# Performance work log

Measured on AMD Instinct MI355X. Metric: run time of the kernel, lower is better.

Reference implementation:

```python
"""Hybrid bidirectional encoder trunk: DEPTH layers of [half-step SwiGLU FFN] -> [parallel gated merge of three token mixers: bidirectional HGRN2 recurrence, gated short conv, 2-D neighbourhood attention] -> [half-step SwiGLU FFN], then a final RMSNorm.
The same parameters are applied to two request groups:
  x_prompt (BATCH, SEQ, D_MODEL)         -> y_prompt (BATCH, SEQ, D_MODEL)
  x_sample (DEC_BATCH, DEC_SEQ, D_MODEL) -> y_sample (DEC_BATCH, DEC_SEQ, D_MODEL)
Tokens form a grid with row = t // GRID_W, column = t % GRID_W.
"""
import jax, jax.numpy as jnp
from jax import lax
import numpy as np

D_MODEL = 1024
BATCH = 16
SEQ = 2048
DEPTH = 4
DEC_BATCH = 8
DEC_SEQ = 4096

GRID_W = 64
RMS_EPS = 1e-6
F_FLOOR = 1e-30
MASK_VALUE = -1e30
D_FF = 2816
HG_HEADS = 4
HG_DK = 128
HG_DV = 128
HG_KWIDTH = HG_HEADS * HG_DK
HG_WIDTH = HG_HEADS * HG_DV
HG_CHUNK = 64
CV_GROUPS = 4
CV_GROUP_DIM = 128
CV_WIDTH = CV_GROUPS * CV_GROUP_DIM
CONV_K = 3
NA_HEADS = 8
NA_DH = 64
NA_WIDTH = NA_HEADS * NA_DH
NA_KH = 8
NA_KW = 16
NA_QB = 16
NA_NQB = GRID_W // NA_QB
NA_KBW = NA_QB + NA_KW
NA_SCALE = NA_DH ** -0.5
IN_WIDTHS = (HG_KWIDTH, HG_WIDTH, HG_KWIDTH, HG_KWIDTH, HG_WIDTH,
             CV_WIDTH, CV_WIDTH, CV_WIDTH,
             NA_WIDTH, NA_WIDTH, NA_WIDTH,
             D_MODEL, D_MODEL, D_MODEL)
N_IN = sum(IN_WIDTHS)


def rmsnorm(x, gain):
    x32 = x.astype(jnp.float32)
    y = x32 * lax.rsqrt(jnp.mean(x32 * x32, axis=-1, keepdims=True) + RMS_EPS)
    return (y * gain.astype(jnp.float32)).astype(x.dtype)


def swiglu_ffn(x, norm_g, w_gu, w_down):
    h = rmsnorm(x, norm_g) @ w_gu
    a, b = jnp.split(h, 2, axis=-1)
    return (jax.nn.silu(a) * b) @ w_down


def hgrn2_lower_bounds(lb_logits):
    p = jax.nn.softmax(lb_logits.astype(jnp.float32), axis=1)
    return jnp.cumsum(p, axis=1) - p[:, :1]


def hgrn2_gates(z, lb):
    z32 = z.astype(jnp.float32)
    f = lb + (1.0 - lb) * jax.nn.sigmoid(z32)
    logf = jnp.log(jnp.maximum(f, F_FLOOR))
    k = (1.0 - lb) * jax.nn.sigmoid(-z32)
    return k, logf


def hgrn2_chunk_scan(q, k, v, logf):
    B, T, H, DK = q.shape
    DV = v.shape[-1]
    C = HG_CHUNK
    N = T // C

    def to_chunks(a):
        return a.reshape(B, N, C, H, a.shape[-1]).transpose(1, 0, 3, 2, 4)

    tri = jnp.asarray(np.tril(np.ones((C, C), dtype=bool)))[:, :, None]

    def step(S, inp):
        qc, kc, vc, lc = inp
        b = jnp.cumsum(lc, axis=2)
        o_inter = jnp.einsum('bhtk,bhkv->bhtv', qc * jnp.exp(b), S)
        diff = b[:, :, :, None, :] - b[:, :, None, :, :]
        decay = jnp.where(tri, jnp.exp(jnp.where(tri, diff, 0.0)), 0.0)
        A = jnp.einsum('bhtk,bhtsk->bhts', qc, decay * kc[:, :, None, :, :])
        o_intra = jnp.einsum('bhts,bhsv->bhtv', A, vc)
        b_end = b[:, :, -1, :]
        S = jnp.exp(b_end)[..., None] * S + jnp.einsum(
            'bhsk,bhsv->bhkv', kc * jnp.exp(b_end[:, :, None, :] - b), vc)
        return S, o_inter + o_intra

    S0 = jnp.zeros((B, H, DK, DV), jnp.float32)
    _, o = lax.scan(step, S0, (to_chunks(q), to_chunks(k), to_chunks(v), to_chunks(logf)))
    return o.transpose(1, 0, 3, 2, 4).reshape(B, T, H, DV)


def neighbourhood_attention(q, k, v, rpb):
    B, T, H, dh = q.shape
    rows = T // GRID_W
    kh = min(NA_KH, rows)
    qg = q.reshape(B, rows, NA_NQB, NA_QB, H, dh).transpose(1, 0, 2, 3, 4, 5)
    kg = k.reshape(B, rows, GRID_W, H, dh)
    vg = v.reshape(B, rows, GRID_W, H, dh)
    qcol = np.arange(GRID_W).reshape(NA_NQB, NA_QB)
    kstart = np.clip(np.arange(NA_NQB) * NA_QB - NA_KW // 2, 0, GRID_W - NA_KBW)
    kcol = kstart[:, None] + np.arange(NA_KBW)
    cs = np.clip(qcol - NA_KW // 2, 0, GRID_W - NA_KW)
    col_ok = jnp.asarray((kcol[:, None, :] >= cs[..., None]) & (kcol[:, None, :] < cs[..., None] + NA_KW))
    dc = np.clip(kcol[:, None, :] - qcol[..., None] + NA_KW - 1, 0, 2 * NA_KW - 2)
    rpb_col = rpb.astype(jnp.float32)[:, :, dc]

    def one_row(args):
        r, q_row = args
        rs = jnp.clip(r - kh // 2, 0, rows - kh)
        k_win = lax.dynamic_slice_in_dim(kg, rs, kh, axis=1)[:, :, kcol]
        v_win = lax.dynamic_slice_in_dim(vg, rs, kh, axis=1)[:, :, kcol]
        s = jnp.einsum('bjqhd,bajkhd->bhjqak', q_row, k_win).astype(jnp.float32) * NA_SCALE
        dr = rs + jnp.arange(kh) - r + NA_KH - 1
        bias = jnp.take(rpb_col, dr, axis=1).transpose(0, 2, 3, 1, 4)
        s = jnp.where(col_ok[:, :, None, :], s + bias, MASK_VALUE)
        p = jax.nn.softmax(s, axis=(-2, -1))
        o = jnp.einsum('bhjqak,bajkhd->bjqhd', p.astype(v_win.dtype), v_win)
        return o.reshape(B, GRID_W, H * dh)

    out = lax.map(one_row, (jnp.arange(rows), qg))
    return out.transpose(1, 0, 2, 3).reshape(B, T, H * dh)


def hybrid_mixer(u, layer_lb, w_in, hg_out_norm, w_hg_out, conv_w, conv_b, w_cv_out,
                 na_rpb, w_na_out, w_out):
    B, T, _ = u.shape
    proj = u @ w_in
    splits = np.cumsum(IN_WIDTHS)[:-1].tolist()
    (hq, hi, hzf, hzb, hg, ca, cb, cc, nq, nk, nv, g_hg, g_cv, g_na) = jnp.split(proj, splits, axis=-1)

    q = hq.reshape(B, T, HG_HEADS, HG_DK).astype(jnp.float32)
    v = hi.reshape(B, T, HG_HEADS, HG_DV).astype(jnp.float32)
    k_f, logf_f = hgrn2_gates(hzf.reshape(B, T, HG_HEADS, HG_DK), layer_lb[0].reshape(HG_HEADS, HG_DK))
    k_b, logf_b = hgrn2_gates(hzb.reshape(B, T, HG_HEADS, HG_DK), layer_lb[1].reshape(HG_HEADS, HG_DK))
    flip = lambda a: jnp.flip(a, axis=1)
    o = hgrn2_chunk_scan(q, k_f, v, logf_f) + flip(hgrn2_chunk_scan(flip(q), flip(k_b), flip(v), flip(logf_b)))
    o = o * lax.rsqrt(jnp.mean(o * o, axis=-1, keepdims=True) + RMS_EPS) \
        * hg_out_norm.astype(jnp.float32).reshape(HG_HEADS, HG_DV)
    o = o.reshape(B, T, HG_WIDTH) * jax.nn.silu(hg.astype(jnp.float32))
    y_hg = o.astype(u.dtype) @ w_hg_out

    z = cc * ca
    zc = lax.conv_general_dilated(z, conv_w[:, None, :].astype(z.dtype), window_strides=(1,),
                                  padding=((CONV_K // 2, CONV_K // 2),),
                                  dimension_numbers=('NWC', 'WIO', 'NWC'),
                                  feature_group_count=CV_WIDTH)
    y_cv = (cb * (zc + conv_b)) @ w_cv_out

    o_na = neighbourhood_attention(nq.reshape(B, T, NA_HEADS, NA_DH), nk.reshape(B, T, NA_HEADS, NA_DH),
                                   nv.reshape(B, T, NA_HEADS, NA_DH), na_rpb)
    y_na = o_na @ w_na_out

    m = jax.nn.sigmoid(g_hg) * y_hg + jax.nn.sigmoid(g_cv) * y_cv + jax.nn.sigmoid(g_na) * y_na
    return m @ w_out


def run_trunk(x, ffn1_norm, ffn1_w_gu, ffn1_w_down, mix_norm, w_in, hg_lb_logits, hg_out_norm,
              w_hg_out, conv_w, conv_b, w_cv_out, na_rpb, w_na_out, w_out,
              ffn2_norm, ffn2_w_gu, ffn2_w_down, final_norm):
    lb_all = hgrn2_lower_bounds(hg_lb_logits)
    for l in range(DEPTH):
        x = x + 0.5 * swiglu_ffn(x, ffn1_norm[l], ffn1_w_gu[l], ffn1_w_down[l])
        x = x + hybrid_mixer(rmsnorm(x, mix_norm[l]), lb_all[:, l], w_in[l], hg_out_norm[l], w_hg_out[l],
                             conv_w[l], conv_b[l], w_cv_out[l], na_rpb[l], w_na_out[l], w_out[l])
        x = x + 0.5 * swiglu_ffn(x, ffn2_norm[l], ffn2_w_gu[l], ffn2_w_down[l])
    return rmsnorm(x, final_norm)


def setup_inputs(seed: int = 0) -> dict:
    key = jax.random.key(seed)
    ks = jax.random.split(key, 24)
    nrm = lambda k, shape, scale: jax.random.normal(k, shape, jnp.float32) * scale
    L, D = DEPTH, D_MODEL
    return {
        'x_prompt': nrm(ks[0], (BATCH, SEQ, D), 1.0),
        'x_sample': nrm(ks[1], (DEC_BATCH, DEC_SEQ, D), 1.0),
        'ffn1_norm': 1.0 + nrm(ks[2], (L, D), 0.02),
        'ffn1_w_gu': nrm(ks[3], (L, D, 2 * D_FF), D ** -0.5),
        'ffn1_w_down': nrm(ks[4], (L, D_FF, D), D_FF ** -0.5),
        'mix_norm': 1.0 + nrm(ks[5], (L, D), 0.02),
        'w_in': nrm(ks[6], (L, D, N_IN), D ** -0.5),
        'hg_lb_logits': 1.0 + nrm(ks[7], (2, L, HG_KWIDTH), 0.1),
        'hg_out_norm': 1.0 + nrm(ks[8], (L, HG_WIDTH), 0.02),
        'w_hg_out': nrm(ks[9], (L, HG_WIDTH, D), HG_WIDTH ** -0.5),
        'conv_w': nrm(ks[10], (L, CONV_K, CV_WIDTH), CONV_K ** -0.5),
        'conv_b': nrm(ks[11], (L, CV_WIDTH), 0.01),
        'w_cv_out': nrm(ks[12], (L, CV_WIDTH, D), CV_WIDTH ** -0.5),
        'na_rpb': nrm(ks[13], (L, NA_HEADS, 2 * NA_KH - 1, 2 * NA_KW - 1), 0.1),
        'w_na_out': nrm(ks[14], (L, NA_WIDTH, D), NA_WIDTH ** -0.5),
        'w_out': nrm(ks[15], (L, D, D), D ** -0.5),
        'ffn2_norm': 1.0 + nrm(ks[16], (L, D), 0.02),
        'ffn2_w_gu': nrm(ks[17], (L, D, 2 * D_FF), D ** -0.5),
        'ffn2_w_down': nrm(ks[18], (L, D_FF, D), D_FF ** -0.5),
        'final_norm': 1.0 + nrm(ks[19], (D,), 0.02),
    }


def reference(x_prompt, x_sample, ffn1_norm, ffn1_w_gu, ffn1_w_down, mix_norm, w_in, hg_lb_logits,
              hg_out_norm, w_hg_out, conv_w, conv_b, w_cv_out, na_rpb, w_na_out, w_out,
              ffn2_norm, ffn2_w_gu, ffn2_w_down, final_norm):
    y_prompt = run_trunk(x_prompt, ffn1_norm, ffn1_w_gu, ffn1_w_down, mix_norm, w_in, hg_lb_logits,
                         hg_out_norm, w_hg_out, conv_w, conv_b, w_cv_out, na_rpb, w_na_out, w_out,
                         ffn2_norm, ffn2_w_gu, ffn2_w_down, final_norm)
    y_sample = run_trunk(x_sample, ffn1_norm, ffn1_w_gu, ffn1_w_down, mix_norm, w_in, hg_lb_logits,
                         hg_out_norm, w_hg_out, conv_w, conv_b, w_cv_out, na_rpb, w_na_out, w_out,
                         ffn2_norm, ffn2_w_gu, ffn2_w_down, final_norm)
    return (y_prompt, y_sample)
```

## Files before the change

kernel.hip:

```cpp
#include <hip/hip_runtime.h>
#include <hip/hip_cooperative_groups.h>
#include <cstdio>
#include <cstdint>
namespace cg = cooperative_groups;
#ifndef ONE_LAUNCH
#define ONE_LAUNCH 1
#endif
#ifndef REP_HG
#define REP_HG 1
#endif
#ifndef REP_NA
#define REP_NA 1
#endif
#ifndef REP_SYNC
#define REP_SYNC 1
#endif
#ifndef REP_GEMM
#define REP_GEMM 1
#endif
#ifndef REP_M3
#define REP_M3 1
#endif
namespace pg8 {
#define PG8_LAS __attribute__((address_space(3)))
// ... 244 lines not shown
#undef PG8_SA
#undef PG8_SB
#undef PG8_STAGE
#undef PG8_LDA
#undef PG8_LDB
#undef PG8_MMA
#undef PG8_WAIT_V
#undef PG8_WAIT_L
#undef PG8_BAR
#undef PG8_SCHED
}
}
#define LAS __attribute__((address_space(3)))
typedef unsigned short bf16;
typedef unsigned v4u __attribute__((ext_vector_type(4)));
typedef unsigned v2u __attribute__((ext_vector_type(2)));
typedef short v4i16_t __attribute__((ext_vector_type(4)));
using pg8::f32x4; using pg8::bf16x8; using pg8::cvt_pk_bf16;

constexpr int D = 1024, FF = 2816, NLAYER = 4, TG = 16384, NGROUP = 4, NTHR = 512, NWAVES = 8;
constexpr int PA_LD = 5632, PG_LD = 3072;
constexpr int C_HQ = 0, C_HI = 512, C_HZF = 1024, C_HZB = 1536, C_HG = 2048, C_CA = 2560, C_CB = 3072, C_CC = 3584, C_NQ = 4096, C_NK = 4608, C_NV = 5120;
constexpr size_t MiB = 1u << 20;
constexpr size_t WS_CTL = 0, CTL_BYTES = 1 * MiB, WS_W = 1 * MiB, WS_XB = 221 * MiB, WS_SSQ = 253 * MiB, WS_PA = 254 * MiB, WS_PG = 430 * MiB, WS_O3 = 526 * MiB, WS_OD = 574 * MiB, WS_END = 638 * MiB;
constexpr size_t OFF_GU1 = 0, OFF_D1 = 5767168, OFF_IN = 8650752, OFF_HG = 17563648, OFF_CV = 18087936, OFF_NA = 18612224, OFF_OUT = 19136512, OFF_GU2 = 20185088, OFF_D2 = 25952256, LAYER_EL = 28835840;
constexpr int LDS_BYTES = 147456, LDS_MISC = 147456 - 64;
constexpr int CW_BAR = 4096;

__device__ __forceinline__ unsigned f2bf(float f) { unsigned u = __float_as_uint(f); return (u + 0x7fffu + ((u >> 16) & 1u)) >> 16; }
__device__ __forceinline__ float bf2f(unsigned b) { return __uint_as_float(b << 16); }
__device__ __forceinline__ float bflo(unsigned w) { return __uint_as_float(w << 16); }
__device__ __forceinline__ float bfhi(unsigned w) { return __uint_as_float(w & 0xffff0000u); }
__device__ __forceinline__ float sigm(float v) { return __builtin_amdgcn_rcpf(1.0f + __expf(-v)); }
__device__ __forceinline__ float wave_sum(float v) {
#pragma unroll
    for (int o = 1; o < 64; o <<= 1) v += __shfl_xor(v, o);
    return v;
}

__device__ __forceinline__ void cvt_item(const float* W, int K, int N, bf16* WT, const float* gain, bool permgu, LAS float* scr, int item, int lane) {
    const int nblk = N / 32, kb = item / nblk, nb = item % nblk, k0 = 64 * kb, n0 = 32 * nb;
#pragma unroll 8
    for (int i = 0; i < 32; ++i) { const int kk = 2 * i + (lane >> 5); const float g = gain ? gain[k0 + kk] : 1.0f; scr[kk * 33 + (lane & 31)] = W[(size_t)(k0 + kk) * N + n0 + (lane & 31)] * g; }
    asm volatile("s_waitcnt lgkmcnt(0)" ::: "memory");
    int dn0 = n0;
    if (permgu) { const int half = n0 >= FF ? 1 : 0; const int j = n0 - half * FF; dn0 = (j >> 7) * 256 + half * 128 + (j & 127); }
    const int c = lane & 7;
#pragma unroll
    for (int j = 0; j < 4; ++j) { const int n = (lane >> 3) + 8 * j; const LAS float* s = scr + (8 * c) * 33 + n;
        v4u o; o.x = cvt_pk_bf16(s[0 * 33], s[1 * 33]); o.y = cvt_pk_bf16(s[2 * 33], s[3 * 33]); o.z = cvt_pk_bf16(s[4 * 33], s[5 * 33]); o.w = cvt_pk_bf16(s[6 * 33], s[7 * 33]);
        *(v4u*)(WT + (size_t)(dn0 + n) * K + k0 + 8 * c) = o; }
    asm volatile("s_waitcnt lgkmcnt(0)" ::: "memory");
}

template <int K> __device__ __forceinline__ f32x4 mma_lds(f32x4 acc, const LAS bf16* A, int pa, const LAS bf16* B, int pb, int lane) {
    const int r = lane & 15, q = lane >> 4;
#pragma unroll
    for (int ks = 0; ks < K / 32; ++ks) {
        const bf16x8 a = *(const LAS bf16x8*)(A + r * pa + ks * 32 + q * 8);
        const bf16x8 b = *(const LAS bf16x8*)(B + r * pb + ks * 32 + q * 8);
        acc = __builtin_amdgcn_mfma_f32_16x16x32_bf16(a, b, acc, 0, 0, 0);
    }
    return acc;
}

constexpr int H_QT = 0, H_KT = 17408, H_KTT = 34816, H_VT = 53248, H_ST = 57856, H_AM = 66560, H_SEG = 75776, H_ER = 77824, H_EE = 78336;
template <int NVT> __device__ __forceinline__ void hgrn2_item(LAS unsigned char* lds, const bf16* PA, float* OD, const float* lb_logits, int layer, int item, int T, int tid) {
    const int lane = tid & 63, wave = __builtin_amdgcn_readfirstlane(tid >> 6), c16 = lane & 15, quad = lane >> 4;
    constexpr int NVS = 8 / NVT, VW = 16 * NVT, VTHR = 128 * NVT, VSH = (NVT == 2) ? 2 : 1;
    const int vs = item % NVS, dir = (item / NVS) & 1, h = (item / (2 * NVS)) & 3, seq = item / (8 * NVS);
    const int base = seq * T;
    const int k = tid & 127, tq = tid >> 7;
    LAS bf16* QT = (LAS bf16*)(lds + H_QT); LAS bf16* KT = (LAS bf16*)(lds + H_KT); LAS bf16* KTT = (LAS bf16*)(lds + H_KTT);
    LAS bf16* VT = (LAS bf16*)(lds + H_VT); LAS bf16* STt = (LAS bf16*)(lds + H_ST); LAS bf16* AM = (LAS bf16*)(lds + H_AM);
    LAS float* SEG = (LAS float*)(lds + H_SEG); LAS float* ER = (LAS float*)(lds + H_ER); LAS float* EE = (LAS float*)(lds + H_EE);
    float lb;
    { float lg[4], mx = -3e38f;
#pragma unroll
      for (int l = 0; l < 4; ++l) { lg[l] = lb_logits[(dir * 4 + l) * 512 + h * 128 + k]; mx = fmaxf(mx, lg[l]); }
      float tot = 0.f, num = 0.f;
#pragma unroll
      for (int l = 0; l < 4; ++l) { const float e = __expf(lg[l] - mx); tot += e; if (l >= 1 && l <= layer) num += e; }
      lb = num / tot; }
    const float oml = 1.0f - lb;
    const int nchunk = T / 64;
    const bf16* zsrc = PA + (dir ? C_HZB : C_HZF) + h * 128 + k;
    const bf16* qsrc = PA + C_HQ + h * 128 + k;
    const bf16* vsrc = PA + C_HI + h * 128 + vs * VW + (tid & (VW / 8 - 1)) * 8;
    float* odst = OD + (size_t)dir * TG * 512 + h * 128 + vs * VW;
    unsigned short zr[16], qr[16]; v4u vr = {0u, 0u, 0u, 0u};
#define HG_ROW(tau) (base + (dir ? (T - 1 - (tau)) : (tau)))
#define HG_LOAD(c) do { _Pragma("unroll") for (int i = 0; i < 16; ++i) { const size_t ro = (size_t)HG_ROW((c) * 64 + 16 * tq + i) * PA_LD; zr[i] = zsrc[ro]; qr[i] = qsrc[ro]; } \
        if (tid < VTHR) vr = *(const v4u*)(vsrc + (size_t)HG_ROW((c) * 64 + (tid >> VSH)) * PA_LD); } while (0)
    HG_LOAD(0);
    f32x4 accS[NVT];
#pragma unroll
    for (int e = 0; e < NVT; ++e) accS[e] = (f32x4){0.f, 0.f, 0.f, 0.f};
    for (int c = 0; c < nchunk; ++c) {
        float b[16], kv[16]; float cum = 0.f;
#pragma unroll
        for (int i = 0; i < 16; ++i) { const float zf = bf2f(zr[i]); const float sg = sigm(zf); const float f = lb + oml * sg; cum += __logf(fmaxf(f, 1e-30f)); b[i] = cum; kv[i] = oml * (1.0f - sg); }
        SEG[tq * 128 + k] = cum;
        __syncthreads();
        const float s0 = SEG[k], s1 = SEG[128 + k], s2 = SEG[256 + k], s3 = SEG[384 + k];
        const float pre = tq == 0 ? 0.f : (tq == 1 ? s0 : (tq == 2 ? s0 + s1 : (s0 + s1) + s2));
        const float r = s0 + s1, bend = (s0 + s1) + (s2 + s3);
        unsigned kpk[8];
#pragma unroll
        for (int i = 0; i < 16; ++i) {
            const float bt = pre + b[i];
            const float eq = __expf(fminf(bt - r, 80.f)), ek = __expf(fminf(r - bt, 80.f));
            const unsigned qb = f2bf(bf2f(qr[i]) * eq), kb = f2bf(kv[i] * ek);
            const int tau = 16 * tq + i;
            QT[tau * 136 + k] = (bf16)qb; KT[tau * 136 + k] = (bf16)kb;
            if (i & 1) kpk[i >> 1] |= kb << 16; else kpk[i >> 1] = kb;
        }
        *(LAS v4u*)(KTT + k * 72 + 16 * tq) = (v4u){kpk[0], kpk[1], kpk[2], kpk[3]};
        *(LAS v4u*)(KTT + k * 72 + 16 * tq + 8) = (v4u){kpk[4], kpk[5], kpk[6], kpk[7]};
        if (tq == 0) { ER[k] = __expf(r); EE[k] = __expf(bend - r); }
        if (tid < VTHR) { const int s = tid >> VSH, vq = tid & (VW / 8 - 1);
            VT[(vq * 8 + 0) * 72 + s] = (bf16)(vr.x & 0xffffu); VT[(vq * 8 + 1) * 72 + s] = (bf16)(vr.x >> 16);
            VT[(vq * 8 + 2) * 72 + s] = (bf16)(vr.y & 0xffffu); VT[(vq * 8 + 3) * 72 + s] = (bf16)(vr.y >> 16);
            VT[(vq * 8 + 4) * 72 + s] = (bf16)(vr.z & 0xffffu); VT[(vq * 8 + 5) * 72 + s] = (bf16)(vr.z >> 16);
            VT[(vq * 8 + 6) * 72 + s] = (bf16)(vr.w & 0xffffu); VT[(vq * 8 + 7) * 72 + s] = (bf16)(vr.w >> 16); }
        __syncthreads();
        if (c + 1 < nchunk) HG_LOAD(c + 1);
#pragma unroll
        for (int e = 0; e < 2; ++e) { const int id = wave * 2 + e, tt = id >> 2, st = id & 3;
            f32x4 a = (f32x4){0.f, 0.f, 0.f, 0.f};
            if (st <= tt) a = mma_lds<128>(a, QT + tt * 16 * 136, 136, KT + st * 16 * 136, 136, lane);
#pragma unroll
            for (int i = 0; i < 4; ++i) { const int t = tt * 16 + quad * 4 + i, s = st * 16 + c16; const float val = (st <= tt && s <= t) ? a[i] : 0.f; AM[t * 72 + s] = (bf16)f2bf(val); } }
        { const f32x4 erv = *(const LAS f32x4*)(ER + wave * 16 + quad * 4);
#pragma unroll
          for (int e = 0; e < NVT; ++e) { const f32x4 sp = accS[e] * erv; v2u w; w.x = cvt_pk_bf16(sp[0], sp[1]); w.y = cvt_pk_bf16(sp[2], sp[3]);
              *(LAS v2u*)(STt + (e * 16 + c16) * 136 + wave * 16 + quad * 4) = w; } }
        __syncthreads();
        if ((wave >> 2) < NVT) { const int tt = wave & 3, vt = wave >> 2; f32x4 o = (f32x4){0.f, 0.f, 0.f, 0.f};
          o = mma_lds<128>(o, QT + tt * 16 * 136, 136, STt + vt * 16 * 136, 136, lane);
          o = mma_lds<64>(o, AM + tt * 16 * 72, 72, VT + vt * 16 * 72, 72, lane);
#pragma unroll
          for (int i = 0; i < 4; ++i) { const int tau = c * 64 + tt * 16 + quad * 4 + i; odst[(size_t)HG_ROW(tau) * 512 + vt * 16 + c16] = o[i]; } }
        { const f32x4 erv = *(const LAS f32x4*)(ER + wave * 16 + quad * 4); const f32x4 eev = *(const LAS f32x4*)(EE + wave * 16 + quad * 4);
#pragma unroll
          for (int e = 0; e < NVT; ++e) { f32x4 sp = accS[e] * erv; sp = mma_lds<64>(sp, KTT + wave * 16 * 72, 72, VT + e * 16 * 72, 72, lane); accS[e] = sp * eev; } }
    }
    __syncthreads();
#undef HG_ROW
#undef HG_LOAD
}

__device__ __forceinline__ void na_item(LAS unsigned char* lds, const bf16* PA, const float* rpb, bf16* ONA, int item, int T, int tid) {
    const int lane = tid & 63, h = __builtin_amdgcn_readfirstlane(tid >> 6), c16 = lane & 15, quad = lane >> 4;
    const int ips = T / 16, seq = item / ips, rem = item % ips, r = rem >> 2, j = rem & 3;
    const int rows = T / 64, rs = min(max(r - 4, 0), rows - 8), kstart = (j == 0) ? 0 : (j == 1) ? 8 : (j == 2) ? 24 : 32;
    const int base = seq * T, qtok = base + r * 64 + 16 * j + c16;
    const bf16* qp = PA + (size_t)qtok * PA_LD + C_NQ + h * 64 + quad * 8;
    const bf16x8 Qb0 = *(const bf16x8*)qp, Qb1 = *(const bf16x8*)(qp + 32);
    const int qcol = 16 * j + c16, cs = min(max(qcol - 8, 0), 48);
    v4u vbuf[8];
#define NA_VLOAD(qd) do { _Pragma("unroll") for (int it = 0; it < 8; ++it) { const int idx = it * 64 + lane, key = idx >> 3, dg = idx & 7; \
        const int tok = base + (rs + 2 * (qd) + (key >> 5)) * 64 + kstart + (key & 31); vbuf[it] = *(const v4u*)(PA + (size_t)tok * PA_LD + C_NV + h * 64 + dg * 8); } } while (0)
    NA_VLOAD(0);
    const float* rp = rpb + h * 465;
    f32x4 sacc[16]; float mx = -3e38f;
    int dcv[8]; bool okv[8];
#pragma unroll
    for (int e = 0; e < 8; ++e) { const int kcol = kstart + (e >> 2) * 16 + quad * 4 + (e & 3); okv[e] = (kcol >= cs) && (kcol < cs + 16); dcv[e] = min(max(kcol - qcol + 15, 0), 30); }
#pragma unroll
    for (int a = 0; a < 8; ++a) {
        const float* rpa = rp + (rs + a - r + 7) * 31;
#pragma unroll
// ... 94 lines not shown
        unsigned nloc = b.st[0], nx = b.st[1];
        if (nloc == 0u) { xcd_barrier_complete(bar, b.x, nloc, nx); b.st[0] = nloc; b.st[1] = nx; }
        const unsigned old = xb_add(&bar[XB_XSUB(b.x)], 1u);
        const unsigned gen = old / nloc;
        if (old + 1u == (gen + 1u) * nloc) {
            __builtin_amdgcn_fence(__ATOMIC_RELEASE, "agent");
            asm volatile("s_waitcnt vmcnt(0)" ::: "memory");
            const unsigned og = xb_add(&bar[XB_TOP], 1u);
            const unsigned tg = og / nx;
            if (og + 1u == (tg + 1u) * nx) xb_add(&bar[XB_TOPGEN], 1u);
            else XB_SPIN(xb_ld(&bar[XB_TOPGEN]) == tg, bar);
            __builtin_amdgcn_fence(__ATOMIC_ACQUIRE, "agent");
            xb_add(&bar[XB_XGEN(b.x)], 1u);
            asm volatile("s_waitcnt vmcnt(0)" ::: "memory");
        } else {
            XB_SPIN(xb_ld(&bar[XB_XGEN(b.x)]) == gen, bar);
            __builtin_amdgcn_fence(__ATOMIC_ACQUIRE, "agent");
            asm volatile("s_waitcnt vmcnt(0)" ::: "memory");
        }
    }
    __syncthreads();
}
struct Args { const float* in[20]; float* out; unsigned char* ws; int ph_lo, ph_hi; };
enum { K_CVT = 0, K_G0, K_UP, K_RES, K_M1, K_M2, K_M3, K_M4, K_GF };

__global__ void __launch_bounds__(NTHR, 2) mk_fwd(Args args) {
    extern __shared__ __attribute__((aligned(16))) unsigned char lds_raw[];
    LAS unsigned char* lds = (LAS unsigned char*)lds_raw;
    cg::grid_group grid = cg::this_grid();
    const int hi = args.ph_hi;
    { volatile LAS unsigned* st0 = (volatile LAS unsigned*)(lds + LDS_MISC + 32); if (threadIdx.x < 2) st0[threadIdx.x] = 0u; __syncthreads(); }
    XcdBarrier xbar = xcd_barrier_post((unsigned*)(args.ws + WS_CTL) + CW_BAR, (volatile LAS unsigned*)(lds + LDS_MISC + 32));
    for (int ph = args.ph_lo; ph < hi; ++ph) {
        int bid = blockIdx.x, G = gridDim.x; asm volatile("" : "+s"(bid), "+s"(G));
        int tid = threadIdx.x; asm volatile("" : "+v"(tid));
        const int lane = tid & 63, wave = __builtin_amdgcn_readfirstlane(tid >> 6);
        const int gw = bid * NWAVES + wave, NGW = G * NWAVES;
        int kind, g = 0, l = 0, s = 0;
        if (ph == 0) kind = K_CVT;
        else { const int q = ph - 1; g = q / 38; const int r = q % 38;
            if (r == 0) kind = K_G0; else if (r == 37) kind = K_GF;
            else { l = (r - 1) / 9; s = (r - 1) % 9; kind = (s == 0 || s == 7) ? K_UP : (s == 1 || s == 8 || s == 6) ? K_RES : (s == 2) ? K_M1 : (s == 3) ? K_M2 : (s == 4) ? K_M3 : K_M4; } }
        unsigned char* ws = args.ws;
        bf16* XB = (bf16*)(ws + WS_XB); float* SSQ = (float*)(ws + WS_SSQ);
        bf16* PA = (bf16*)(ws + WS_PA); bf16* PG = (bf16*)(ws + WS_PG);
        bf16* OHG = (bf16*)(ws + WS_O3); bf16* OCV = OHG + (size_t)TG * 512; bf16* ONA = OCV + (size_t)TG * 512;
        float* OD = (float*)(ws + WS_OD);
        const bf16* Wl = (const bf16*)(ws + WS_W) + (size_t)l * LAYER_EL;
        const int T = g < 2 ? 2048 : 4096;
        float* X = args.out + (size_t)g * TG * D;

        if (kind == K_CVT) {
            LAS float* scr = (LAS float*)(lds + wave * 16384);
            constexpr int I_GU = 16 * 176, I_DN = 44 * 32, I_IN = 16 * 272, I_MX = 8 * 32, I_OUT = 16 * 32;
            constexpr int I_LAYER = 2 * I_GU + 2 * I_DN + I_IN + 3 * I_MX + I_OUT;
            for (int it = gw; it < NLAYER * I_LAYER; it += NGW) {
                const int ll = it / I_LAYER; int r = it % I_LAYER; bf16* Wd = (bf16*)(ws + WS_W) + (size_t)ll * LAYER_EL;
                const float* src; const float* gain = nullptr; int K, N; size_t off; bool perm = false;
                if (r < I_GU) { src = args.in[3] + (size_t)ll * D * 2 * FF; K = D; N = 2 * FF; off = OFF_GU1; gain = args.in[2] + ll * D; perm = true; }
                else if ((r -= I_GU) < I_DN) { src = args.in[4] + (size_t)ll * FF * D; K = FF; N = D; off = OFF_D1; }
                else if ((r -= I_DN) < I_IN) { src = args.in[6] + (size_t)ll * D * 8704; K = D; N = 8704; off = OFF_IN; gain = args.in[5] + ll * D; }
                else if ((r -= I_IN) < I_MX) { src = args.in[9] + (size_t)ll * 512 * D; K = 512; N = D; off = OFF_HG; }
                else if ((r -= I_MX) < I_MX) { src = args.in[12] + (size_t)ll * 512 * D; K = 512; N = D; off = OFF_CV; }
                else if ((r -= I_MX) < I_MX) { src = args.in[14] + (size_t)ll * 512 * D; K = 512; N = D; off = OFF_NA; }
                else if ((r -= I_MX) < I_OUT) { src = args.in[15] + (size_t)ll * D * D; K = D; N = D; off = OFF_OUT; }
                else if ((r -= I_OUT) < I_GU) { src = args.in[17] + (size_t)ll * D * 2 * FF; K = D; N = 2 * FF; off = OFF_GU2; gain = args.in[16] + ll * D; perm = true; }
                else { r -= I_GU; src = args.in[18] + (size_t)ll * FF * D; K = FF; N = D; off = OFF_D2; }
                cvt_item(src, K, N, Wd + off, gain, perm, scr, r, lane);
            }
        } else if (kind == K_G0) {
            const float* xin = (g < 2 ? args.in[0] : args.in[1]) + (size_t)(g & 1) * TG * D;
            for (int row = gw; row < TG; row += NGW) {
                const f32x4* xr = (const f32x4*)(xin + (size_t)row * D) + lane; v2u* bo = (v2u*)(XB + (size_t)row * D) + lane;
                float ss = 0.f;
#pragma unroll
                for (int j = 0; j < 4; ++j) { const f32x4 v = xr[64 * j]; v2u w; w.x = cvt_pk_bf16(v[0], v[1]); w.y = cvt_pk_bf16(v[2], v[3]); bo[64 * j] = w; ss += (v[0] * v[0] + v[1] * v[1]) + (v[2] * v[2] + v[3] * v[3]); }
                ss = wave_sum(ss);
                if (lane < 16) SSQ[(size_t)row * 16 + lane] = lane == 0 ? ss : 0.f;
            }
        } else if (kind == K_UP) {
            pg8::Gemm gm{XB, Wl + (s == 7 ? OFF_GU2 : OFF_GU1), TG, 2 * FF, D}; pg8::StaticOrder S; S.init(TG, 2 * FF, G, bid);
            pg8::EpiSwiGLU E{PA, SSQ};
#ifndef NO_UP
            for (int rep = 0; rep < REP_GEMM; ++rep) pg8::gemm_phase<pg8::EpiSwiGLU, pg8::StaticOrder, true, true>(lds, gm, S, E);
#endif
        } else if (kind == K_RES) {
            const int K = (s == 6) ? D : FF; const size_t off = (s == 6) ? OFF_OUT : (s == 1 ? OFF_D1 : OFF_D2);
            pg8::Gemm gm{PA, Wl + off, TG, D, K}; pg8::StaticOrder S; S.init(TG, D, G, bid);
            pg8::EpiRes E{XB, SSQ, (s == 6) ? 1.0f : 0.5f};
#ifndef NO_RES
            pg8::gemm_phase<pg8::EpiRes, pg8::StaticOrder, true, true>(lds, gm, S, E);
#endif
        } else if (kind == K_M1) {
            pg8::Gemm gm{XB, Wl + OFF_IN, TG, 8704, D}; pg8::StaticOrder S; S.init(TG, 8704, G, bid);
            pg8::EpiProj E{PA, PG, SSQ};
#ifndef NO_PROJ
            for (int rep = 0; rep < REP_GEMM; ++rep) pg8::gemm_phase<pg8::EpiProj, pg8::StaticOrder, true, true>(lds, gm, S, E);
#endif
        } else if (kind == K_M2) {
#ifndef NO_HG
            for (int rep = 0; rep < REP_HG; ++rep) {
                if (g < 2) { for (int it = bid; it < 256; it += G) hgrn2_item<2>(lds, PA, OD, args.in[7], l, it, T, tid); }
                else       { for (int it = bid; it < 256; it += G) hgrn2_item<1>(lds, PA, OD, args.in[7], l, it, T, tid); }
            }
#endif
            const float* rpb = args.in[13] + (size_t)l * 8 * 465;
            const int vcu = (G % 8 == 0) ? (bid % 8) * (G / 8) + bid / 8 : bid;
            const int nNA = TG / 16, ipb = (nNA + G - 1) / G;
            for (int rep = 0; rep < REP_NA; ++rep)
                for (int q = 0; q < ipb; ++q) { const int it = vcu * ipb + q; if (it < nNA) {
#ifndef NO_NA
                    na_item(lds, PA, rpb, ONA, it, T, tid);
#endif
                    __syncthreads(); } }
        } else if (kind == K_M3) {
            const float* gno = args.in[8] + l * 512; const float* cw = args.in[10] + l * 3 * 512; const float* cbias = args.in[11] + l * 512;
            const int c0 = lane * 8;
            for (int rep = 0; rep < REP_M3; ++rep) for (int row = gw; row < TG; row += NGW) {
                const f32x4* pf = (const f32x4*)(OD + (size_t)row * 512 + c0); const f32x4* pbk = (const f32x4*)(OD + (size_t)TG * 512 + (size_t)row * 512 + c0);
                const f32x4 f0 = pf[0], f1 = pf[1], b0 = pbk[0], b1 = pbk[1];
                float o[8]; float ss = 0.f;
#pragma unroll
                for (int e = 0; e < 4; ++e) { o[e] = f0[e] + b0[e]; o[4 + e] = f1[e] + b1[e]; }
#pragma unroll
                for (int e = 0; e < 8; ++e) ss += o[e] * o[e];
                ss += __shfl_xor(ss, 1); ss += __shfl_xor(ss, 2); ss += __shfl_xor(ss, 4); ss += __shfl_xor(ss, 8);
                const float rs = __builtin_amdgcn_rsqf(ss * (1.0f / 128.0f) + 1e-6f);
                const bf16* prow = PA + (size_t)row * PA_LD;
                const v4u hgw = *(const v4u*)(prow + C_HG + c0);
                const float hgv[8] = {bflo(hgw.x), bfhi(hgw.x), bflo(hgw.y), bfhi(hgw.y), bflo(hgw.z), bfhi(hgw.z), bflo(hgw.w), bfhi(hgw.w)};
                const f32x4 gn0 = *(const f32x4*)(gno + c0), gn1 = *(const f32x4*)(gno + c0 + 4);
                const float gn[8] = {gn0[0], gn0[1], gn0[2], gn0[3], gn1[0], gn1[1], gn1[2], gn1[3]};
                float r8[8];
#pragma unroll
                for (int e = 0; e < 8; ++e) r8[e] = o[e] * rs * gn[e] * (hgv[e] * sigm(hgv[e]));
                v4u wo; wo.x = cvt_pk_bf16(r8[0], r8[1]); wo.y = cvt_pk_bf16(r8[2], r8[3]); wo.z = cvt_pk_bf16(r8[4], r8[5]); wo.w = cvt_pk_bf16(r8[6], r8[7]);
                *(v4u*)(OHG + (size_t)row * 512 + c0) = wo;
                const int tl = row & (T - 1);
                const v4u a1 = *(const v4u*)(prow + C_CA + c0), c1 = *(const v4u*)(prow + C_CC + c0), bb = *(const v4u*)(prow + C_CB + c0);
                v4u a0 = {0u, 0u, 0u, 0u}, cc0 = a0, a2 = a0, cc2 = a0;
                if (tl > 0) { a0 = *(const v4u*)(prow - PA_LD + C_CA + c0); cc0 = *(const v4u*)(prow - PA_LD + C_CC + c0); }
                if (tl < T - 1) { a2 = *(const v4u*)(prow + PA_LD + C_CA + c0); cc2 = *(const v4u*)(prow + PA_LD + C_CC + c0); }
                const float zm[8] = {bflo(a0.x) * bflo(cc0.x), bfhi(a0.x) * bfhi(cc0.x), bflo(a0.y) * bflo(cc0.y), bfhi(a0.y) * bfhi(cc0.y), bflo(a0.z) * bflo(cc0.z), bfhi(a0.z) * bfhi(cc0.z), bflo(a0.w) * bflo(cc0.w), bfhi(a0.w) * bfhi(cc0.w)};
                const float zc[8] = {bflo(a1.x) * bflo(c1.x), bfhi(a1.x) * bfhi(c1.x), bflo(a1.y) * bflo(c1.y), bfhi(a1.y) * bfhi(c1.y), bflo(a1.z) * bflo(c1.z), bfhi(a1.z) * bfhi(c1.z), bflo(a1.w) * bflo(c1.w), bfhi(a1.w) * bfhi(c1.w)};
                const float zp[8] = {bflo(a2.x) * bflo(cc2.x), bfhi(a2.x) * bfhi(cc2.x), bflo(a2.y) * bflo(cc2.y), bfhi(a2.y) * bfhi(cc2.y), bflo(a2.z) * bflo(cc2.z), bfhi(a2.z) * bfhi(cc2.z), bflo(a2.w) * bflo(cc2.w), bfhi(a2.w) * bfhi(cc2.w)};
                const float cbv[8] = {bflo(bb.x), bfhi(bb.x), bflo(bb.y), bfhi(bb.y), bflo(bb.z), bfhi(bb.z), bflo(bb.w), bfhi(bb.w)};
// ... 13 lines not shown
            }
            { pg8::Gemm gm{OCV, Wl + OFF_CV, TG, D, 512}; pg8::EpiMerge<1> E{PG, PA};
#ifndef NO_MERGE
            pg8::gemm_phase<pg8::EpiMerge<1>, pg8::StaticOrder, true, true>(lds, gm, S, E);
#endif
            }
            { pg8::Gemm gm{ONA, Wl + OFF_NA, TG, D, 512}; pg8::EpiMerge<2> E{PG, PA};
#ifndef NO_MERGE
            pg8::gemm_phase<pg8::EpiMerge<2>, pg8::StaticOrder, true, true>(lds, gm, S, E);
#endif
            }
        } else {
            const f32x4* fg = (const f32x4*)args.in[19] + lane;
            for (int row = gw; row < TG; row += NGW) {
                const float rs = pg8::row_rs(SSQ, row);
                f32x4* xo = (f32x4*)(X + (size_t)row * D) + lane; const v2u* bi = (const v2u*)(XB + (size_t)row * D) + lane;
#pragma unroll
                for (int j = 0; j < 4; ++j) { const v2u w = bi[64 * j]; const f32x4 v = {bflo(w.x), bfhi(w.x), bflo(w.y), bfhi(w.y)}; xo[64 * j] = v * fg[64 * j] * rs; }
            }
        }
        if (ph + 1 < hi) { for (int rep = 0; rep < REP_SYNC; ++rep) { if (ph == 0) grid.sync(); else xcd_barrier(xbar); } }
    }
}
constexpr int N_PHASES = 1 + NGROUP * (1 + NLAYER * 9 + 1);

extern "C" void kernel_launch(void* const* d_in, const int* in_sizes, int n_in, void* d_out, int out_size, void* d_ws, size_t ws_size, hipStream_t stream) {
    static int grid = 0;
    if (grid == 0) {
        if (n_in != 20 || ws_size < WS_END) { fprintf(stderr, "kernel_launch: unexpected n_in %d / ws %zu\n", n_in, ws_size); grid = -1; return; }
        int dev = 0, cus = 0, per_cu = 0;
        hipGetDevice(&dev); hipDeviceGetAttribute(&cus, hipDeviceAttributeMultiprocessorCount, dev);
        hipFuncSetAttribute((const void*)mk_fwd, hipFuncAttributeMaxDynamicSharedMemorySize, LDS_BYTES);
        hipOccupancyMaxActiveBlocksPerMultiprocessor(&per_cu, (const void*)mk_fwd, NTHR, LDS_BYTES);
        if (per_cu < 1) per_cu = 1;
        grid = cus * per_cu;
        (void)hipGetLastError();
    }
    if (grid < 0) return;
    hipMemsetAsync((char*)d_ws + WS_CTL, 0, CTL_BYTES, stream);
    Args a{};
    for (int i = 0; i < 20; ++i) a.in[i] = (const float*)d_in[i];
    a.out = (float*)d_out; a.ws = (unsigned char*)d_ws;
#if ONE_LAUNCH
    a.ph_lo = 0; a.ph_hi = N_PHASES;
    void* kargs[] = {&a};
    hipError_t e = hipLaunchCooperativeKernel((const void*)mk_fwd, dim3(grid), dim3(NTHR), kargs, LDS_BYTES, stream);
    if (e != hipSuccess) fprintf(stderr, "cooperative launch failed: %s (grid %d)\n", hipGetErrorString(e), grid);
// ... 5 lines not shown
```

Measured before the change: 21.66 ms.

## Split HGRN2 chunk scan into parallel per-chunk prep and lean sequential scan

The bidirectional HGRN2 recurrence is split into two phases. A fully parallel prep phase computes each chunk's gate cumsums, decayed Q/K tiles and the masked intra-chunk attention matrix and writes them to a workspace scratch buffer. A separate scan phase streams these precomputed blocks with double-buffered LDS and only runs the inter-chunk state recurrence, with its output stored as bf16 instead of fp32. This moves transcendental and MMA work off the sequential critical path and halves OD traffic, at the cost of an extra grid phase and barrier per layer, a large scratch round-trip through memory, and reduced output precision.

```diff
diff --git a/kernel.hip b/kernel.hip
--- a/kernel.hip
+++ b/kernel.hip
@@ -290,9 +290,10 @@
 constexpr int PA_LD = 5632, PG_LD = 3072;
 constexpr int C_HQ = 0, C_HI = 512, C_HZF = 1024, C_HZB = 1536, C_HG = 2048, C_CA = 2560, C_CB = 3072, C_CC = 3584, C_NQ = 4096, C_NK = 4608, C_NV = 5120;
 constexpr size_t MiB = 1u << 20;
-constexpr size_t WS_CTL = 0, CTL_BYTES = 1 * MiB, WS_W = 1 * MiB, WS_XB = 221 * MiB, WS_SSQ = 253 * MiB, WS_PA = 254 * MiB, WS_PG = 430 * MiB, WS_O3 = 526 * MiB, WS_OD = 574 * MiB, WS_END = 638 * MiB;
+constexpr size_t WS_CTL = 0, CTL_BYTES = 1 * MiB, WS_W = 1 * MiB, WS_XB = 221 * MiB, WS_SSQ = 253 * MiB, WS_PA = 254 * MiB, WS_PG = 430 * MiB, WS_ONA = 526 * MiB, WS_OD = 542 * MiB, WS_SCR = 574 * MiB, WS_END = 664 * MiB;
 constexpr size_t OFF_GU1 = 0, OFF_D1 = 5767168, OFF_IN = 8650752, OFF_HG = 17563648, OFF_CV = 18087936, OFF_NA = 18612224, OFF_OUT = 19136512, OFF_GU2 = 20185088, OFF_D2 = 25952256, LAYER_EL = 28835840;
 constexpr int LDS_BYTES = 147456, LDS_MISC = 147456 - 64;
+constexpr int PH_PER_GROUP = 1 + NLAYER * 10 + 1;
 constexpr int CW_BAR = 4096;
 
 __device__ __forceinline__ unsigned f2bf(float f) { unsigned u = __float_as_uint(f); return (u + 0x7fffu + ((u >> 16) & 1u)) >> 16; }
@@ -332,16 +333,16 @@
     return acc;
 }
 
-constexpr int H_QT = 0, H_KT = 17408, H_KTT = 34816, H_VT = 53248, H_ST = 57856, H_AM = 66560, H_SEG = 75776, H_ER = 77824, H_EE = 78336;
-template <int NVT> __device__ __forceinline__ void hgrn2_item(LAS unsigned char* lds, const bf16* PA, float* OD, const float* lb_logits, int layer, int item, int T, int tid) {
+constexpr int HP_QT = 0, HP_KTT = 17408, HP_AM = 35840, HP_ER = 45056, HP_EE = 45568, HP_BLK = 46080;
+constexpr int HP_KT = 46080, HP_SEG = 63488;
+constexpr int HS_VT = 46080, HS_ST = 50688, HS_BUF = 59392;
+__device__ __forceinline__ void hg_prep_item(LAS unsigned char* lds, const bf16* PA, unsigned char* SCR, const float* lb_logits, int layer, int item, int T, int tid) {
     const int lane = tid & 63, wave = __builtin_amdgcn_readfirstlane(tid >> 6), c16 = lane & 15, quad = lane >> 4;
-    constexpr int NVS = 8 / NVT, VW = 16 * NVT, VTHR = 128 * NVT, VSH = (NVT == 2) ? 2 : 1;
-    const int vs = item % NVS, dir = (item / NVS) & 1, h = (item / (2 * NVS)) & 3, seq = item / (8 * NVS);
+    const int nchunk = T / 64, c = item % nchunk, sd = item / nchunk, dir = sd & 1, h = (sd >> 1) & 3, seq = sd >> 3;
     const int base = seq * T;
     const int k = tid & 127, tq = tid >> 7;
-    LAS bf16* QT = (LAS bf16*)(lds + H_QT); LAS bf16* KT = (LAS bf16*)(lds + H_KT); LAS bf16* KTT = (LAS bf16*)(lds + H_KTT);
-    LAS bf16* VT = (LAS bf16*)(lds + H_VT); LAS bf16* STt = (LAS bf16*)(lds + H_ST); LAS bf16* AM = (LAS bf16*)(lds + H_AM);
-    LAS float* SEG = (LAS float*)(lds + H_SEG); LAS float* ER = (LAS float*)(lds + H_ER); LAS float* EE = (LAS float*)(lds + H_EE);
+    LAS bf16* QT = (LAS bf16*)(lds + HP_QT); LAS bf16* KT = (LAS bf16*)(lds + HP_KT); LAS bf16* KTT = (LAS bf16*)(lds + HP_KTT); LAS bf16* AM = (LAS bf16*)(lds + HP_AM);
+    LAS float* SEG = (LAS float*)(lds + HP_SEG); LAS float* ER = (LAS float*)(lds + HP_ER); LAS float* EE = (LAS float*)(lds + HP_EE);
     float lb;
     { float lg[4], mx = -3e38f;
 #pragma unroll
@@ -351,71 +352,92 @@
       for (int l = 0; l < 4; ++l) { const float e = __expf(lg[l] - mx); tot += e; if (l >= 1 && l <= layer) num += e; }
       lb = num / tot; }
     const float oml = 1.0f - lb;
-    const int nchunk = T / 64;
     const bf16* zsrc = PA + (dir ? C_HZB : C_HZF) + h * 128 + k;
     const bf16* qsrc = PA + C_HQ + h * 128 + k;
+    unsigned short zr[16], qr[16];
+#pragma unroll
+    for (int i = 0; i < 16; ++i) { const int tau = c * 64 + 16 * tq + i; const size_t ro = (size_t)(base + (dir ? (T - 1 - tau) : tau)) * PA_LD; zr[i] = zsrc[ro]; qr[i] = qsrc[ro]; }
+    float b[16], kv[16]; float cum = 0.f;
+#pragma unroll
+    for (int i = 0; i < 16; ++i) { const float zf = bf2f(zr[i]); const float sg = sigm(zf); const float f = lb + oml * sg; cum += __logf(fmaxf(f, 1e-30f)); b[i] = cum; kv[i] = oml * (1.0f - sg); }
+    SEG[tq * 128 + k] = cum;
+    __syncthreads();
+    const float s0 = SEG[k], s1 = SEG[128 + k], s2 = SEG[256 + k], s3 = SEG[384 + k];
+    const float pre = tq == 0 ? 0.f : (tq == 1 ? s0 : (tq == 2 ? s0 + s1 : (s0 + s1) + s2));
+    const float r = s0 + s1, bend = (s0 + s1) + (s2 + s3);
+    unsigned kpk[8];
+#pragma unroll
+    for (int i = 0; i < 16; ++i) {
+        const float bt = pre + b[i];
+        const float eq = __expf(fminf(bt - r, 80.f)), ek = __expf(fminf(r - bt, 80.f));
+        const unsigned qb = f2bf(bf2f(qr[i]) * eq), kb = f2bf(kv[i] * ek);
+        const int tau = 16 * tq + i;
+        QT[tau * 136 + k] = (bf16)qb; KT[tau * 136 + k] = (bf16)kb;
+        if (i & 1) kpk[i >> 1] |= kb << 16; else kpk[i >> 1] = kb;
+    }
+    *(LAS v4u*)(KTT + k * 72 + 16 * tq) = (v4u){kpk[0], kpk[1], kpk[2], kpk[3]};
+    *(LAS v4u*)(KTT + k * 72 + 16 * tq + 8) = (v4u){kpk[4], kpk[5], kpk[6], kpk[7]};
+    if (tq == 0) { ER[k] = __expf(r); EE[k] = __expf(bend - r); }
+    __syncthreads();
+#pragma unroll
+    for (int e = 0; e < 2; ++e) { const int id = wave * 2 + e, tt = id >> 2, st = id & 3;
+        f32x4 a = (f32x4){0.f, 0.f, 0.f, 0.f};
+        if (st <= tt) a = mma_lds<128>(a, QT + tt * 16 * 136, 136, KT + st * 16 * 136, 136, lane);
+#pragma unroll
+        for (int i = 0; i < 4; ++i) { const int t = tt * 16 + quad * 4 + i, s = st * 16 + c16; const float val = (st <= tt && s <= t) ? a[i] : 0.f; AM[t * 72 + s] = (bf16)f2bf(val); } }
+    __syncthreads();
+    unsigned char* dst = SCR + (size_t)item * HP_BLK;
+#pragma unroll
+    for (int j = 0; j < 6; ++j) { const int idx = tid + 512 * j; if (idx < HP_BLK / 16) *(v4u*)(dst + (size_t)idx * 16) = *(const LAS v4u*)(lds + idx * 16); }
+    __syncthreads();
+}
+
+template <int NVT> __device__ __forceinline__ void hg_scan_item(LAS unsigned char* lds, const bf16* PA, const unsigned char* SCR, bf16* OD, int item, int T, int tid) {
+    constexpr int NVS = 8 / NVT, VW = 16 * NVT, VTHR = 128 * NVT, VSH = (NVT == 2) ? 2 : 1;
+    const int lane = tid & 63, wave = __builtin_amdgcn_readfirstlane(tid >> 6), c16 = lane & 15, quad = lane >> 4;
+    const int vs = item % NVS, sd = item / NVS, dir = sd & 1, h = (sd >> 1) & 3, seq = sd >> 3;
+    const int base = seq * T, nchunk = T / 64;
+    const unsigned char* blk = SCR + (size_t)sd * nchunk * HP_BLK;
     const bf16* vsrc = PA + C_HI + h * 128 + vs * VW + (tid & (VW / 8 - 1)) * 8;
-    float* odst = OD + (size_t)dir * TG * 512 + h * 128 + vs * VW;
-    unsigned short zr[16], qr[16]; v4u vr = {0u, 0u, 0u, 0u};
+    bf16* odst = OD + (size_t)dir * TG * 512 + h * 128 + vs * VW;
+    v4u pre[6]; v4u vr = {0u, 0u, 0u, 0u}; f32x4 erv, eev;
 #define HG_ROW(tau) (base + (dir ? (T - 1 - (tau)) : (tau)))
-#define HG_LOAD(c) do { _Pragma("unroll") for (int i = 0; i < 16; ++i) { const size_t ro = (size_t)HG_ROW((c) * 64 + 16 * tq + i) * PA_LD; zr[i] = zsrc[ro]; qr[i] = qsrc[ro]; } \
+#define HS_LOAD(c) do { const unsigned char* bp = blk + (size_t)(c) * HP_BLK; \
+        _Pragma("unroll") for (int j = 0; j < 6; ++j) { const int idx = tid + 512 * j; if (idx < HP_BLK / 16) pre[j] = *(const v4u*)(bp + (size_t)idx * 16); } \
+        erv = *(const f32x4*)(bp + HP_ER + (wave * 16 + quad * 4) * 4); eev = *(const f32x4*)(bp + HP_EE + (wave * 16 + quad * 4) * 4); \
         if (tid < VTHR) vr = *(const v4u*)(vsrc + (size_t)HG_ROW((c) * 64 + (tid >> VSH)) * PA_LD); } while (0)
-    HG_LOAD(0);
+    HS_LOAD(0);
     f32x4 accS[NVT];
 #pragma unroll
     for (int e = 0; e < NVT; ++e) accS[e] = (f32x4){0.f, 0.f, 0.f, 0.f};
     for (int c = 0; c < nchunk; ++c) {
-        float b[16], kv[16]; float cum = 0.f;
-#pragma unroll
-        for (int i = 0; i < 16; ++i) { const float zf = bf2f(zr[i]); const float sg = sigm(zf); const float f = lb + oml * sg; cum += __logf(fmaxf(f, 1e-30f)); b[i] = cum; kv[i] = oml * (1.0f - sg); }
-        SEG[tq * 128 + k] = cum;
-        __syncthreads();
-        const float s0 = SEG[k], s1 = SEG[128 + k], s2 = SEG[256 + k], s3 = SEG[384 + k];
-        const float pre = tq == 0 ? 0.f : (tq == 1 ? s0 : (tq == 2 ? s0 + s1 : (s0 + s1) + s2));
-        const float r = s0 + s1, bend = (s0 + s1) + (s2 + s3);
-        unsigned kpk[8];
-#pragma unroll
-        for (int i = 0; i < 16; ++i) {
-            const float bt = pre + b[i];
-            const float eq = __expf(fminf(bt - r, 80.f)), ek = __expf(fminf(r - bt, 80.f));
-            const unsigned qb = f2bf(bf2f(qr[i]) * eq), kb = f2bf(kv[i] * ek);
-            const int tau = 16 * tq + i;
-            QT[tau * 136 + k] = (bf16)qb; KT[tau * 136 + k] = (bf16)kb;
-            if (i & 1) kpk[i >> 1] |= kb << 16; else kpk[i >> 1] = kb;
-        }
-        *(LAS v4u*)(KTT + k * 72 + 16 * tq) = (v4u){kpk[0], kpk[1], kpk[2], kpk[3]};
-        *(LAS v4u*)(KTT + k * 72 + 16 * tq + 8) = (v4u){kpk[4], kpk[5], kpk[6], kpk[7]};
-        if (tq == 0) { ER[k] = __expf(r); EE[k] = __expf(bend - r); }
+        LAS unsigned char* B = lds + (c & 1) * HS_BUF;
+        LAS bf16* QT = (LAS bf16*)(B + HP_QT); LAS bf16* KTT = (LAS bf16*)(B + HP_KTT); LAS bf16* AM = (LAS bf16*)(B + HP_AM);
+        LAS bf16* VT = (LAS bf16*)(B + HS_VT); LAS bf16* STt = (LAS bf16*)(B + HS_ST);
+#pragma unroll
+        for (int j = 0; j < 6; ++j) { const int idx = tid + 512 * j; if (idx < HP_BLK / 16) *(LAS v4u*)(B + idx * 16) = pre[j]; }
         if (tid < VTHR) { const int s = tid >> VSH, vq = tid & (VW / 8 - 1);
             VT[(vq * 8 + 0) * 72 + s] = (bf16)(vr.x & 0xffffu); VT[(vq * 8 + 1) * 72 + s] = (bf16)(vr.x >> 16);
             VT[(vq * 8 + 2) * 72 + s] = (bf16)(vr.y & 0xffffu); VT[(vq * 8 + 3) * 72 + s] = (bf16)(vr.y >> 16);
             VT[(vq * 8 + 4) * 72 + s] = (bf16)(vr.z & 0xffffu); VT[(vq * 8 + 5) * 72 + s] = (bf16)(vr.z >> 16);
             VT[(vq * 8 + 6) * 72 + s] = (bf16)(vr.w & 0xffffu); VT[(vq * 8 + 7) * 72 + s] = (bf16)(vr.w >> 16); }
-        __syncthreads();
-        if (c + 1 < nchunk) HG_LOAD(c + 1);
-#pragma unroll
-        for (int e = 0; e < 2; ++e) { const int id = wave * 2 + e, tt = id >> 2, st = id & 3;
-            f32x4 a = (f32x4){0.f, 0.f, 0.f, 0.f};
-            if (st <= tt) a = mma_lds<128>(a, QT + tt * 16 * 136, 136, KT + st * 16 * 136, 136, lane);
-#pragma unroll
-            for (int i = 0; i < 4; ++i) { const int t = tt * 16 + quad * 4 + i, s = st * 16 + c16; const float val = (st <= tt && s <= t) ? a[i] : 0.f; AM[t * 72 + s] = (bf16)f2bf(val); } }
-        { const f32x4 erv = *(const LAS f32x4*)(ER + wave * 16 + quad * 4);
-#pragma unroll
-          for (int e = 0; e < NVT; ++e) { const f32x4 sp = accS[e] * erv; v2u w; w.x = cvt_pk_bf16(sp[0], sp[1]); w.y = cvt_pk_bf16(sp[2], sp[3]);
-              *(LAS v2u*)(STt + (e * 16 + c16) * 136 + wave * 16 + quad * 4) = w; } }
+        f32x4 sp[NVT]; const f32x4 ee_c = eev;
+#pragma unroll
+        for (int e = 0; e < NVT; ++e) { sp[e] = accS[e] * erv; v2u w; w.x = cvt_pk_bf16(sp[e][0], sp[e][1]); w.y = cvt_pk_bf16(sp[e][2], sp[e][3]);
+            *(LAS v2u*)(STt + (e * 16 + c16) * 136 + wave * 16 + quad * 4) = w; }
+        if (c + 1 < nchunk) HS_LOAD(c + 1);
         __syncthreads();
         if ((wave >> 2) < NVT) { const int tt = wave & 3, vt = wave >> 2; f32x4 o = (f32x4){0.f, 0.f, 0.f, 0.f};
           o = mma_lds<128>(o, QT + tt * 16 * 136, 136, STt + vt * 16 * 136, 136, lane);
           o = mma_lds<64>(o, AM + tt * 16 * 72, 72, VT + vt * 16 * 72, 72, lane);
 #pragma unroll
-          for (int i = 0; i < 4; ++i) { const int tau = c * 64 + tt * 16 + quad * 4 + i; odst[(size_t)HG_ROW(tau) * 512 + vt * 16 + c16] = o[i]; } }
-        { const f32x4 erv = *(const LAS f32x4*)(ER + wave * 16 + quad * 4); const f32x4 eev = *(const LAS f32x4*)(EE + wave * 16 + quad * 4);
-#pragma unroll
-          for (int e = 0; e < NVT; ++e) { f32x4 sp = accS[e] * erv; sp = mma_lds<64>(sp, KTT + wave * 16 * 72, 72, VT + e * 16 * 72, 72, lane); accS[e] = sp * eev; } }
+          for (int i = 0; i < 4; ++i) { const int tau = c * 64 + tt * 16 + quad * 4 + i; odst[(size_t)HG_ROW(tau) * 512 + vt * 16 + c16] = (bf16)f2bf(o[i]); } }
+#pragma unroll
+        for (int e = 0; e < NVT; ++e) { f32x4 t = mma_lds<64>(sp[e], KTT + wave * 16 * 72, 72, VT + e * 16 * 72, 72, lane); accS[e] = t * ee_c; }
     }
     __syncthreads();
 #undef HG_ROW
-#undef HG_LOAD
+#undef HS_LOAD
 }
 
 __device__ __forceinline__ void na_item(LAS unsigned char* lds, const bf16* PA, const float* rpb, bf16* ONA, int item, int T, int tid) {
@@ -556,7 +578,7 @@
     __syncthreads();
 }
 struct Args { const float* in[20]; float* out; unsigned char* ws; int ph_lo, ph_hi; };
-enum { K_CVT = 0, K_G0, K_UP, K_RES, K_M1, K_M2, K_M3, K_M4, K_GF };
+enum { K_CVT = 0, K_G0, K_UP, K_RES, K_M1, K_M2A, K_M2B, K_M3, K_M4, K_GF };
 
 __global__ void __launch_bounds__(NTHR, 2) mk_fwd(Args args) {
     extern __shared__ __attribute__((aligned(16))) unsigned char lds_raw[];
@@ -572,14 +594,15 @@
         const int gw = bid * NWAVES + wave, NGW = G * NWAVES;
         int kind, g = 0, l = 0, s = 0;
         if (ph == 0) kind = K_CVT;
-        else { const int q = ph - 1; g = q / 38; const int r = q % 38;
-            if (r == 0) kind = K_G0; else if (r == 37) kind = K_GF;
-            else { l = (r - 1) / 9; s = (r - 1) % 9; kind = (s == 0 || s == 7) ? K_UP : (s == 1 || s == 8 || s == 6) ? K_RES : (s == 2) ? K_M1 : (s == 3) ? K_M2 : (s == 4) ? K_M3 : K_M4; } }
+        else { const int q = ph - 1; g = q / PH_PER_GROUP; const int r = q % PH_PER_GROUP;
+            if (r == 0) kind = K_G0; else if (r == PH_PER_GROUP - 1) kind = K_GF;
+            else { l = (r - 1) / 10; s = (r - 1) % 10;
+                kind = (s == 0 || s == 8) ? K_UP : (s == 1 || s == 9 || s == 7) ? K_RES : (s == 2) ? K_M1 : (s == 3) ? K_M2A : (s == 4) ? K_M2B : (s == 5) ? K_M3 : K_M4; } }
         unsigned char* ws = args.ws;
         bf16* XB = (bf16*)(ws + WS_XB); float* SSQ = (float*)(ws + WS_SSQ);
         bf16* PA = (bf16*)(ws + WS_PA); bf16* PG = (bf16*)(ws + WS_PG);
-        bf16* OHG = (bf16*)(ws + WS_O3); bf16* OCV = OHG + (size_t)TG * 512; bf16* ONA = OCV + (size_t)TG * 512;
-        float* OD = (float*)(ws + WS_OD);
+        bf16* OHG = (bf16*)(ws + WS_SCR); bf16* OCV = OHG + (size_t)TG * 512; bf16* ONA = (bf16*)(ws + WS_ONA);
+        bf16* OD = (bf16*)(ws + WS_OD); unsigned char* SCR = ws + WS_SCR;
         const bf16* Wl = (const bf16*)(ws + WS_W) + (size_t)l * LAYER_EL;
         const int T = g < 2 ? 2048 : 4096;
         float* X = args.out + (size_t)g * TG * D;
@@ -613,15 +636,15 @@
                 if (lane < 16) SSQ[(size_t)row * 16 + lane] = lane == 0 ? ss : 0.f;
             }
         } else if (kind == K_UP) {
-            pg8::Gemm gm{XB, Wl + (s == 7 ? OFF_GU2 : OFF_GU1), TG, 2 * FF, D}; pg8::StaticOrder S; S.init(TG, 2 * FF, G, bid);
+            pg8::Gemm gm{XB, Wl + (s == 8 ? OFF_GU2 : OFF_GU1), TG, 2 * FF, D}; pg8::StaticOrder S; S.init(TG, 2 * FF, G, bid);
             pg8::EpiSwiGLU E{PA, SSQ};
 #ifndef NO_UP
             for (int rep = 0; rep < REP_GEMM; ++rep) pg8::gemm_phase<pg8::EpiSwiGLU, pg8::StaticOrder, true, true>(lds, gm, S, E);
 #endif
         } else if (kind == K_RES) {
-            const int K = (s == 6) ? D : FF; const size_t off = (s == 6) ? OFF_OUT : (s == 1 ? OFF_D1 : OFF_D2);
+            const int K = (s == 7) ? D : FF; const size_t off = (s == 7) ? OFF_OUT : (s == 1 ? OFF_D1 : OFF_D2);
             pg8::Gemm gm{PA, Wl + off, TG, D, K}; pg8::StaticOrder S; S.init(TG, D, G, bid);
-            pg8::EpiRes E{XB, SSQ, (s == 6) ? 1.0f : 0.5f};
+            pg8::EpiRes E{XB, SSQ, (s == 7) ? 1.0f : 0.5f};
 #ifndef NO_RES
             pg8::gemm_phase<pg8::EpiRes, pg8::StaticOrder, true, true>(lds, gm, S, E);
 #endif
@@ -631,12 +654,10 @@
 #ifndef NO_PROJ
             for (int rep = 0; rep < REP_GEMM; ++rep) pg8::gemm_phase<pg8::EpiProj, pg8::StaticOrder, true, true>(lds, gm, S, E);
 #endif
-        } else if (kind == K_M2) {
+        } else if (kind == K_M2A) {
 #ifndef NO_HG
-            for (int rep = 0; rep < REP_HG; ++rep) {
-                if (g < 2) { for (int it = bid; it < 256; it += G) hgrn2_item<2>(lds, PA, OD, args.in[7], l, it, T, tid); }
-                else       { for (int it = bid; it < 256; it += G) hgrn2_item<1>(lds, PA, OD, args.in[7], l, it, T, tid); }
-            }
+            { const int nP = (TG / 64) * 8;
+              for (int rep = 0; rep < REP_HG; ++rep) for (int it = bid; it < nP; it += G) hg_prep_item(lds, PA, SCR, args.in[7], l, it, T, tid); }
 #endif
             const float* rpb = args.in[13] + (size_t)l * 8 * 465;
             const int vcu = (G % 8 == 0) ? (bid % 8) * (G / 8) + bid / 8 : bid;
@@ -647,15 +668,20 @@
                     na_item(lds, PA, rpb, ONA, it, T, tid);
 #endif
                     __syncthreads(); } }
+        } else if (kind == K_M2B) {
+#ifndef NO_HG
+            for (int rep = 0; rep < REP_HG; ++rep) {
+                if (g < 2) { for (int it = bid; it < 256; it += G) hg_scan_item<2>(lds, PA, SCR, OD, it, T, tid); }
+                else       { for (int it = bid; it < 256; it += G) hg_scan_item<1>(lds, PA, SCR, OD, it, T, tid); }
+            }
+#endif
         } else if (kind == K_M3) {
             const float* gno = args.in[8] + l * 512; const float* cw = args.in[10] + l * 3 * 512; const float* cbias = args.in[11] + l * 512;
             const int c0 = lane * 8;
             for (int rep = 0; rep < REP_M3; ++rep) for (int row = gw; row < TG; row += NGW) {
-                const f32x4* pf = (const f32x4*)(OD + (size_t)row * 512 + c0); const f32x4* pbk = (const f32x4*)(OD + (size_t)TG * 512 + (size_t)row * 512 + c0);
-                const f32x4 f0 = pf[0], f1 = pf[1], b0 = pbk[0], b1 = pbk[1];
-                float o[8]; float ss = 0.f;
-#pragma unroll
-                for (int e = 0; e < 4; ++e) { o[e] = f0[e] + b0[e]; o[4 + e] = f1[e] + b1[e]; }
+                const v4u fw = *(const v4u*)(OD + (size_t)row * 512 + c0), bw = *(const v4u*)(OD + (size_t)TG * 512 + (size_t)row * 512 + c0);
+                float o[8] = {bflo(fw.x) + bflo(bw.x), bfhi(fw.x) + bfhi(bw.x), bflo(fw.y) + bflo(bw.y), bfhi(fw.y) + bfhi(bw.y), bflo(fw.z) + bflo(bw.z), bfhi(fw.z) + bfhi(bw.z), bflo(fw.w) + bflo(bw.w), bfhi(fw.w) + bfhi(bw.w)};
+                float ss = 0.f;
 #pragma unroll
                 for (int e = 0; e < 8; ++e) ss += o[e] * o[e];
                 ss += __shfl_xor(ss, 1); ss += __shfl_xor(ss, 2); ss += __shfl_xor(ss, 4); ss += __shfl_xor(ss, 8);
@@ -715,7 +741,7 @@
         if (ph + 1 < hi) { for (int rep = 0; rep < REP_SYNC; ++rep) { if (ph == 0) grid.sync(); else xcd_barrier(xbar); } }
     }
 }
-constexpr int N_PHASES = 1 + NGROUP * (1 + NLAYER * 9 + 1);
+constexpr int N_PHASES = 1 + NGROUP * PH_PER_GROUP;
 
 extern "C" void kernel_launch(void* const* d_in, const int* in_sizes, int n_in, void* d_out, int out_size, void* d_ws, size_t ws_size, hipStream_t stream) {
     static int grid = 0;
```

Measured after the change: 20.71 ms. 1.05x faster.
